# Kernel optimization log

Measured on AMD Instinct MI355X. Metric: run time of the kernel, lower is better.

Reference implementation:

```python
"""One layer of a hybrid causal decoder trunk (Griffin-style parallel merge).

Inputs:
  x          (BATCH, SEQ, D_MODEL) float32   residual stream
  c          (BATCH, D_MODEL)      float32   per-sequence conditioning vector
  positions  (BATCH, SEQ)          int32     absolute positions (rotary phases)
  + per-layer parameters stacked along a leading DEPTH axis, and a trunk-wide
    HGRN2 lower-bound table of shape (DEPTH + 1, HG_WIDTH).
Output:
  (BATCH, SEQ, D_MODEL)

Per layer:
  mixer sub-layer : adaLN(RMSNorm(x); c) -> ONE combined input projection whose
                    columns feed (a) MLA low-rank q / kv compression + decoupled
                    rotary key, (b) HGRN2 q / forget / input / output-gate heads,
                    (c) two per-channel sigmoid branch gates. Each branch is
                    projected to D_MODEL, gated, summed, then ONE output projection,
                    added through the adaLN residual gate.
  channel sub-layer: adaLN(RMSNorm(x); c) -> gated MLP with a causal depthwise
                    width-3 convolution between up-projection and activation,
                    added through the adaLN residual gate.
"""
import jax, jax.numpy as jnp
from jax import lax
import numpy as np

D_MODEL = 1024
BATCH = 8
SEQ = 4096
DEPTH = 1

MLA_HEADS = 8
NOPE_DIM = 64
ROPE_DIM = 32
QK_DIM = NOPE_DIM + ROPE_DIM
V_DIM = 64
Q_LORA = 512
KV_LORA = 256
ROPE_THETA = 10000.0
Q_BLOCK = 128
MLA_WIDTH = MLA_HEADS * V_DIM
HG_HEADS = 4
HG_KDIM = 128
HG_VDIM = 128
HG_WIDTH = HG_HEADS * HG_KDIM
HG_VWIDTH = HG_HEADS * HG_VDIM
CHUNK = 64
D_FF = 2816
CONV_W = 3
N_MOD = 6
EPS = 1e-6

IN_SPLITS = (Q_LORA, KV_LORA + ROPE_DIM, HG_WIDTH, HG_WIDTH, HG_VWIDTH, HG_VWIDTH, D_MODEL, D_MODEL)
IN_WIDTH = int(sum(IN_SPLITS))


def rms_norm(x, g):
    xf = x.astype(jnp.float32)
    y = xf * lax.rsqrt(jnp.mean(xf * xf, axis=-1, keepdims=True) + EPS)
    return (y * g.astype(jnp.float32)).astype(x.dtype)


def rope_tables(positions):
    inv_freq = ROPE_THETA ** (-jnp.arange(0, ROPE_DIM, 2, dtype=jnp.float32) / ROPE_DIM)
    ang = positions.astype(jnp.float32)[..., None] * inv_freq
    return jnp.cos(ang)[:, :, None, :], jnp.sin(ang)[:, :, None, :]


def rope_tail(t, cos, sin):
    """Rotary on the trailing ROPE_DIM channels of each head (half-split pairs)."""
    t_pass, t_rot = t[..., :NOPE_DIM], t[..., NOPE_DIM:]
    tf = t_rot.astype(jnp.float32)
    t1, t2 = tf[..., : ROPE_DIM // 2], tf[..., ROPE_DIM // 2:]
    rot = jnp.concatenate([t1 * cos - t2 * sin, t2 * cos + t1 * sin], axis=-1)
    return jnp.concatenate([t_pass, rot.astype(t.dtype)], axis=-1)


def causal_attention_blocked(q, k, v):
    """q,k: (B,S,H,QK_DIM), v: (B,S,H,V_DIM); causal softmax over 128-query blocks."""
    B, S, H, _ = q.shape
    nb = S // Q_BLOCK
    scale = 1.0 / float(np.sqrt(QK_DIM))
    qb = q.reshape(B, nb, Q_BLOCK, H, QK_DIM).transpose(1, 0, 2, 3, 4)
    k_pos = jnp.arange(S)

    def block(args):
        qi, i = args
        s = jnp.einsum('bqhd,bkhd->bhqk', qi, k).astype(jnp.float32) * scale
        q_pos = i * Q_BLOCK + jnp.arange(Q_BLOCK)
        mask = k_pos[None, :] <= q_pos[:, None]
        s = jnp.where(mask[None, None], s, -jnp.inf)
        p = jax.nn.softmax(s, axis=-1).astype(v.dtype)
        return jnp.einsum('bhqk,bkhd->bqhd', p, v)

    out = lax.map(block, (qb, jnp.arange(nb)))
    return out.transpose(1, 0, 2, 3, 4).reshape(B, S, H * V_DIM)


def mla_branch(c_q, c_kv_all, cos, sin, q_a_norm_g, w_uq, kv_a_norm_g, w_ukv, q_norm_g, k_norm_g):
    B, S, _ = c_q.shape
    c_q = rms_norm(c_q, q_a_norm_g)
    q = (c_q @ w_uq).reshape(B, S, MLA_HEADS, QK_DIM)
    c_kv, k_rope = c_kv_all[..., :KV_LORA], c_kv_all[..., KV_LORA:]
    c_kv = rms_norm(c_kv, kv_a_norm_g)
    kv = (c_kv @ w_ukv).reshape(B, S, MLA_HEADS, NOPE_DIM + V_DIM)
    k_nope, v = kv[..., :NOPE_DIM], kv[..., NOPE_DIM:]
    k_rope = jnp.broadcast_to(k_rope[:, :, None, :], (B, S, MLA_HEADS, ROPE_DIM))
    k = jnp.concatenate([k_nope, k_rope], axis=-1)
    q = rope_tail(rms_norm(q, q_norm_g), cos, sin)
    k = rope_tail(rms_norm(k, k_norm_g), cos, sin)
    return causal_attention_blocked(q, k, v)


def hgrn2_lower_bound(lb_table, layer):
    """Monotone in layer index: lb_l = sum_{j=1..l+1} softmax(lb_table, axis=0)_j."""
    cum = jnp.cumsum(jax.nn.softmax(lb_table.astype(jnp.float32), axis=0), axis=0)
    return cum[layer + 1] - cum[0]


def hgrn2_branch(q_pre, f_pre, i_in, g_pre, lb, out_norm_g):
    """Chunkwise HGRN2: S_t = diag(f_t) S_{t-1} + (1-f_t) i_t^T,  o_t = S_t^T q_t."""
    B, S, _ = q_pre.shape
    nc = S // CHUNK
    f32 = jnp.float32
    q = jax.nn.silu(q_pre.astype(f32)).reshape(B, S, HG_HEADS, HG_KDIM)
    f = lb + (1.0 - lb) * jax.nn.sigmoid(f_pre.astype(f32))
    log_f = jnp.log(f).reshape(B, S, HG_HEADS, HG_KDIM)
    k = (1.0 - f).reshape(B, S, HG_HEADS, HG_KDIM)
    v = i_in.astype(f32).reshape(B, S, HG_HEADS, HG_VDIM)

    def to_chunks(t):
        return t.reshape(B, nc, CHUNK, HG_HEADS, t.shape[-1]).transpose(1, 0, 3, 2, 4)

    tri = jnp.tril(jnp.ones((CHUNK, CHUNK), dtype=bool))[None, None, :, :, None]

    def step(state, inp):
        qc, kc, vc, lfc = inp
        b = jnp.cumsum(lfc, axis=2)
        inter = jnp.einsum('bhck,bhkv->bhcv', qc * jnp.exp(b), state)
        diff = b[:, :, :, None, :] - b[:, :, None, :, :]
        decay = jnp.exp(jnp.where(tri, diff, -jnp.inf))
        attn = jnp.einsum('bhtk,bhsk,bhtsk->bhts', qc, kc, decay)
        intra = jnp.einsum('bhts,bhsv->bhtv', attn, vc)
        b_last = b[:, :, -1:, :]
        new_state = (jnp.exp(b_last[:, :, 0, :])[..., None] * state
                     + jnp.einsum('bhsk,bhsv->bhkv', kc * jnp.exp(b_last - b), vc))
        return new_state, inter + intra

    state0 = jnp.zeros((B, HG_HEADS, HG_KDIM, HG_VDIM), f32)
    _, o = lax.scan(step, state0, (to_chunks(q), to_chunks(k), to_chunks(v), to_chunks(log_f)))
    o = o.transpose(1, 0, 3, 2, 4).reshape(B, S, HG_HEADS, HG_VDIM)
    o = rms_norm(o, out_norm_g) * jax.nn.silu(g_pre.astype(f32)).reshape(B, S, HG_HEADS, HG_VDIM)
    return o.reshape(B, S, HG_VWIDTH).astype(q_pre.dtype)


def causal_depthwise_conv(u, w, b):
    """u: (B,S,C); w: (CONV_W,C); y_t = b + sum_j w_j u_{t-(CONV_W-1)+j}."""
    S = u.shape[1]
    up = jnp.pad(u, ((0, 0), (CONV_W - 1, 0), (0, 0)))
    y = b
    for j in range(CONV_W):
        y = y + w[j] * up[:, j:j + S, :]
    return y


def setup_inputs(seed: int = 0) -> dict:
    key = jax.random.key(seed)
    ks = jax.random.split(key, 32)
    f32 = jnp.float32
    L = DEPTH

    def nrm(k, shape, scale):
        return jax.random.normal(k, shape, f32) * scale

    def gain(k, shape):
        return 1.0 + 0.02 * jax.random.normal(k, shape, f32)

    x = jax.random.normal(ks[0], (BATCH, SEQ, D_MODEL), f32)
    c = jax.random.normal(ks[1], (BATCH, D_MODEL), f32)
    offsets = jax.random.randint(ks[2], (BATCH, 1), 0, 1024, dtype=jnp.int32)
    positions = offsets + jnp.arange(SEQ, dtype=jnp.int32)[None, :]
    return {
        "x": x,
        "c": c,
        "positions": positions,
        "w_ada": nrm(ks[3], (L, D_MODEL, N_MOD * D_MODEL), 0.5 * D_MODEL ** -0.5),
        "b_ada": nrm(ks[4], (L, N_MOD * D_MODEL), 0.02),
        "norm1_g": gain(ks[5], (L, D_MODEL)),
        "w_in": nrm(ks[6], (L, D_MODEL, IN_WIDTH), D_MODEL ** -0.5),
        "q_a_norm_g": gain(ks[7], (L, Q_LORA)),
        "w_uq": nrm(ks[8], (L, Q_LORA, MLA_HEADS * QK_DIM), Q_LORA ** -0.5),
        "kv_a_norm_g": gain(ks[9], (L, KV_LORA)),
        "w_ukv": nrm(ks[10], (L, KV_LORA, MLA_HEADS * (NOPE_DIM + V_DIM)), KV_LORA ** -0.5),
        "q_norm_g": gain(ks[11], (L, QK_DIM)),
        "k_norm_g": gain(ks[12], (L, QK_DIM)),
        "hg_lower_bound": nrm(ks[13], (L + 1, HG_WIDTH), 0.5),
        "hg_out_norm_g": gain(ks[14], (L, HG_VDIM)),
        "w_branch_a": nrm(ks[15], (L, MLA_WIDTH, D_MODEL), MLA_WIDTH ** -0.5),
        "w_branch_b": nrm(ks[16], (L, HG_VWIDTH, D_MODEL), HG_VWIDTH ** -0.5),
        "w_out": nrm(ks[17], (L, D_MODEL, D_MODEL), D_MODEL ** -0.5),
        "norm2_g": gain(ks[18], (L, D_MODEL)),
        "w_up": nrm(ks[19], (L, D_MODEL, 2 * D_FF), D_MODEL ** -0.5),
        "conv_w": nrm(ks[20], (L, CONV_W, 2 * D_FF), CONV_W ** -0.5),
        "conv_b": nrm(ks[21], (L, 2 * D_FF), 0.02),
        "w_down": nrm(ks[22], (L, D_FF, D_MODEL), D_FF ** -0.5),
    }


def reference(x, c, positions, w_ada, b_ada, norm1_g, w_in, q_a_norm_g, w_uq, kv_a_norm_g,
              w_ukv, q_norm_g, k_norm_g, hg_lower_bound, hg_out_norm_g, w_branch_a,
              w_branch_b, w_out, norm2_g, w_up, conv_w, conv_b, w_down):
    cos, sin = rope_tables(positions)
    split_idx = np.cumsum(IN_SPLITS)[:-1].tolist()
    for l in range(DEPTH):
        mod = (c @ w_ada[l] + b_ada[l])[:, None, :]
        shift1, scale1, gate1, shift2, scale2, gate2 = jnp.split(mod, N_MOD, axis=-1)

        h = rms_norm(x, norm1_g[l]) * (1.0 + scale1) + shift1
        proj = h @ w_in[l]
        c_q, c_kv_all, hq, hf, hi, hg, ga, gb = jnp.split(proj, split_idx, axis=-1)

        y_a = mla_branch(c_q, c_kv_all, cos, sin, q_a_norm_g[l], w_uq[l], kv_a_norm_g[l],
                         w_ukv[l], q_norm_g[l], k_norm_g[l]) @ w_branch_a[l]
        lb = hgrn2_lower_bound(hg_lower_bound, l)
        y_b = hgrn2_branch(hq, hf, hi, hg, lb, hg_out_norm_g[l]) @ w_branch_b[l]

        merged = jax.nn.sigmoid(ga) * y_a + jax.nn.sigmoid(gb) * y_b
        x = x + gate1 * (merged @ w_out[l])

        h2 = rms_norm(x, norm2_g[l]) * (1.0 + scale2) + shift2
        up = causal_depthwise_conv(h2 @ w_up[l], conv_w[l], conv_b[l])
        u_gate, u_val = up[..., :D_FF], up[..., D_FF:]
        x = x + gate2 * ((jax.nn.silu(u_gate) * u_val) @ w_down[l])
    return x
```

## Files before the change

kernel.hip:

```cpp
#include <hip/hip_runtime.h>
#include <hip/hip_cooperative_groups.h>
#include <cstdio>
#include <cstdint>
#include <cmath>
namespace cg = cooperative_groups;
namespace pg8 {
#define PG8_LAS __attribute__((address_space(3)))
typedef unsigned short bf16_t;
typedef short bf16x8 __attribute__((ext_vector_type(8)));
typedef float f32x4 __attribute__((ext_vector_type(4)));
typedef unsigned u32x4 __attribute__((ext_vector_type(4)));
constexpr int BM = 256, BK = 64, HALF = 128, HTB = HALF * BK * 2  , STAGE_BYTES = 8 * HTB, NXCD = 8, WGM = 8;

__host__ __device__ __forceinline__ int lds_byte(int r, int c) { const int st = (r >> 4) * 2 + (c >> 5), rr = r & 15, cc = c & 31, ob = rr * 64 + cc * 2; return st * 1024 + (ob ^ (((ob >> 9) & 1) << 5)); }
__host__ __device__ __forceinline__ void stage_rc(int b, int& R, int& C) { const int st = b / 1024, sb = b % 1024, swz = sb ^ (((sb >> 9) & 1) << 5); R = (st >> 1) * 16 + swz / 64; C = (st & 1) * 32 + (swz % 64) / 2; }
__host__ __device__ __forceinline__ int perm32(int rho) { const int n = rho >> 4, i = rho & 15; return 8 * (i >> 2) + 4 * n + (i & 3); }

struct Unit { int pm, pn, kh; };
struct Gemm { const bf16_t* A; const bf16_t* Bt; int M, N, K, ldk; };

struct StaticOrder {
    int nM, nN, nwg, G, c;
    __host__ __device__ void init(int M, int N, int G_, int c_) { nM = M / BM; nN = N / BM; nwg = nM * nN; G = G_; c = c_; }
    __host__ __device__ bool next(int i, Unit& u) const {
// ... 131 lines not shown
        for (int ai = 0; ai < 2; ++ai) {
            unsigned long long wbv[4][2][2], wav[4][2][2];
#pragma unroll
            for (int m = 0; m < 4; ++m) { const size_t gro = gofs + (size_t)(row0 + ai * HALF + m * 16) * 512;
#pragma unroll
                for (int bj = 0; bj < 2; ++bj)
#pragma unroll
                    for (int n = 0; n < 2; ++n) { wbv[m][bj][n] = *(const unsigned long long*)(gb + gro + bj * HALF + 16 * n);
                        if (u.kh == 0) wav[m][bj][n] = *(const unsigned long long*)(ga + gro + bj * HALF + 16 * n); else wav[m][bj][n] = 0ull; } }
            asm volatile("" ::: "memory");
#pragma unroll
            for (int m = 0; m < 4; ++m) { const size_t off = (size_t)(row0 + ai * HALF + m * 16) * 1024 + col0;
#pragma unroll
                for (int bj = 0; bj < 2; ++bj)
#pragma unroll
                    for (int n = 0; n < 2; ++n) {
                        const unsigned long long wb = wbv[m][bj][n];
                        f32x4 eb;
                        eb[0] = __expf(-fmaxf(__uint_as_float((unsigned)(wb & 0xffffull) << 16), -60.f)); eb[1] = __expf(-fmaxf(__uint_as_float((unsigned)((wb >> 16) & 0xffffull) << 16), -60.f));
                        eb[2] = __expf(-fmaxf(__uint_as_float((unsigned)((wb >> 32) & 0xffffull) << 16), -60.f)); eb[3] = __expf(-fmaxf(__uint_as_float((unsigned)((wb >> 48) & 0xffffull) << 16), -60.f));
                        if (u.kh == 0) {
                            const unsigned long long wa = wav[m][bj][n];
                            f32x4 ea;
                            ea[0] = __expf(-__uint_as_float((unsigned)(wa & 0xffffull) << 16)); ea[1] = __expf(-__uint_as_float((unsigned)((wa >> 16) & 0xffffull) << 16));
                            ea[2] = __expf(-__uint_as_float((unsigned)((wa >> 32) & 0xffffull) << 16)); ea[3] = __expf(-__uint_as_float((unsigned)((wa >> 48) & 0xffffull) << 16));
#pragma unroll
                            for (int e_ = 0; e_ < 4; ++e_) acc[ai][bj][m][n][e_] *= (1.0f + eb[e_]) * __builtin_amdgcn_rcpf(1.0f + ea[e_]);
                        } else {
                            f32x4 o;
#pragma unroll
                            for (int e_ = 0; e_ < 4; ++e_) o[e_] = acc[ai][bj][m][n][e_] * __builtin_amdgcn_rcpf(1.0f + eb[e_]);
                            *(unsigned long long*)(merged + off + bj * HALF + 16 * n) = (unsigned long long)cvt_pk_bf16(o[0], o[1]) | ((unsigned long long)cvt_pk_bf16(o[2], o[3]) << 32);
                        } } }
        }
    }
};

__device__ __forceinline__ float dpp_shr1(float v) { return __builtin_bit_cast(float, __builtin_amdgcn_update_dpp(0, __builtin_bit_cast(int, v), 0x111, 0xf, 0xf, true)); }
struct EpiConvAct {
    static constexpr bool PERM = true, AFTER_DRAIN = false, ROWPERM = true;
    bf16_t* act; bf16_t* edge; const float* cw; const float* cb;
    __device__ __forceinline__ void operator()(const f32x4 (&acc)[2][2][4][2], const Unit& u, int wr, int wc, int fr, int fq) const {
        const int chl = wc * 32 + 8 * fq, ch0 = u.pn * 128 + chl, ucol = u.pn * 256 + chl;
#pragma unroll
        for (int n = 0; n < 2; ++n) {
            const f32x4 wg0 = *(const f32x4*)(cw + ch0 + 4 * n), wg1 = *(const f32x4*)(cw + 5632 + ch0 + 4 * n), wg2 = *(const f32x4*)(cw + 2 * 5632 + ch0 + 4 * n), bg = *(const f32x4*)(cb + ch0 + 4 * n);
            const f32x4 wv0 = *(const f32x4*)(cw + 2816 + ch0 + 4 * n), wv1 = *(const f32x4*)(cw + 5632 + 2816 + ch0 + 4 * n), wv2 = *(const f32x4*)(cw + 2 * 5632 + 2816 + ch0 + 4 * n), bv = *(const f32x4*)(cb + 2816 + ch0 + 4 * n);
#pragma unroll
            for (int ai = 0; ai < 2; ++ai) {
                const int stripe = u.pm * 4 + ai * 2 + wr;
                f32x4 pg1, pg2, pv1, pv2;
#pragma unroll
                for (int e = 0; e < 4; ++e) { pg1[e] = dpp_shr1(acc[ai][0][3][n][e]); pg2[e] = dpp_shr1(acc[ai][0][2][n][e]); pv1[e] = dpp_shr1(acc[ai][1][3][n][e]); pv2[e] = dpp_shr1(acc[ai][1][2][n][e]); }
                f32x4 yg[4], yv[4];
                yg[0] = bg + wg0 * pg2 + wg1 * pg1 + wg2 * acc[ai][0][0][n];
                yg[1] = bg + wg0 * pg1 + wg1 * acc[ai][0][0][n] + wg2 * acc[ai][0][1][n];
                yg[2] = bg + wg0 * acc[ai][0][0][n] + wg1 * acc[ai][0][1][n] + wg2 * acc[ai][0][2][n];
                yg[3] = bg + wg0 * acc[ai][0][1][n] + wg1 * acc[ai][0][2][n] + wg2 * acc[ai][0][3][n];
                yv[0] = bv + wv0 * pv2 + wv1 * pv1 + wv2 * acc[ai][1][0][n];
                yv[1] = bv + wv0 * pv1 + wv1 * acc[ai][1][0][n] + wv2 * acc[ai][1][1][n];
                yv[2] = bv + wv0 * acc[ai][1][0][n] + wv1 * acc[ai][1][1][n] + wv2 * acc[ai][1][2][n];
                yv[3] = bv + wv0 * acc[ai][1][1][n] + wv1 * acc[ai][1][2][n] + wv2 * acc[ai][1][3][n];
                bf16_t* arow = act + (size_t)(stripe * 64 + 4 * fr) * 2816 + ch0 + 4 * n;
#pragma unroll
                for (int m = 0; m < 4; ++m) { f32x4 o;
#pragma unroll
                    for (int e = 0; e < 4; ++e) o[e] = yg[m][e] * __builtin_amdgcn_rcpf(1.0f + __expf(-yg[m][e])) * yv[m][e];
                    *(unsigned long long*)(arow + (size_t)m * 2816) = (unsigned long long)cvt_pk_bf16(o[0], o[1]) | ((unsigned long long)cvt_pk_bf16(o[2], o[3]) << 32); }
                if (fr == 0 || fr == 15) {
                    const int m0 = (fr == 0) ? 0 : 2;
#pragma unroll
                    for (int mm = 0; mm < 2; ++mm)
#pragma unroll
                        for (int bj = 0; bj < 2; ++bj) { const f32x4 x = (fr == 0) ? acc[ai][bj][mm][n] : acc[ai][bj][2 + mm][n];
                            *(unsigned long long*)(edge + ((size_t)stripe * 4 + m0 + mm) * 5632 + ucol + bj * HALF + 4 * n) = (unsigned long long)cvt_pk_bf16(x[0], x[1]) | ((unsigned long long)cvt_pk_bf16(x[2], x[3]) << 32); }
                }
            }
        }
    }
};

struct EpiRowScale {
    static constexpr bool PERM = true, AFTER_DRAIN = false, ROWPERM = false;
    bf16_t* O; int ldc; const float* rs;
    __device__ __forceinline__ void operator()(const f32x4 (&acc)[2][2][4][2], const Unit& u, int wr, int wc, int fr, int fq) const {
        const int row0 = u.pm * BM + wr * 64 + fr, col0 = u.pn * BM + wc * 32 + 8 * fq;
#pragma unroll
        for (int ai = 0; ai < 2; ++ai)
#pragma unroll
            for (int m = 0; m < 4; ++m) { const int row = row0 + ai * HALF + m * 16; const float sc = rs[row]; bf16_t* rowp = O + (size_t)row * ldc + col0;
#pragma unroll
                for (int bj = 0; bj < 2; ++bj) { const f32x4 v0 = acc[ai][bj][m][0] * sc, v1 = acc[ai][bj][m][1] * sc;
                    u32x4 w; w.x = cvt_pk_bf16(v0[0], v0[1]); w.y = cvt_pk_bf16(v0[2], v0[3]); w.z = cvt_pk_bf16(v1[0], v1[1]); w.w = cvt_pk_bf16(v1[2], v1[3]);
                    *(u32x4*)(rowp + bj * HALF) = w; } }
    }
};
struct EpiColScale {
    static constexpr bool PERM = true, AFTER_DRAIN = false, ROWPERM = false;
    bf16_t* O; int ldc; const float* cs;
    __device__ __forceinline__ void operator()(const f32x4 (&acc)[2][2][4][2], const Unit& u, int wr, int wc, int fr, int fq) const {
        const int row0 = u.pm * BM + wr * 64 + fr, col0 = u.pn * BM + wc * 32 + 8 * fq;
        f32x4 sv[2][2];
#pragma unroll
        for (int bj = 0; bj < 2; ++bj)
#pragma unroll
            for (int n = 0; n < 2; ++n) sv[bj][n] = *(const f32x4*)(cs + col0 + bj * HALF + 4 * n);
#pragma unroll
        for (int ai = 0; ai < 2; ++ai)
#pragma unroll
            for (int m = 0; m < 4; ++m) { bf16_t* rowp = O + (size_t)(row0 + ai * HALF + m * 16) * ldc + col0;
#pragma unroll
                for (int bj = 0; bj < 2; ++bj) { const f32x4 v0 = acc[ai][bj][m][0] * sv[bj][0], v1 = acc[ai][bj][m][1] * sv[bj][1];
                    u32x4 w; w.x = cvt_pk_bf16(v0[0], v0[1]); w.y = cvt_pk_bf16(v0[2], v0[3]); w.z = cvt_pk_bf16(v1[0], v1[1]); w.w = cvt_pk_bf16(v1[2], v1[3]);
                    *(u32x4*)(rowp + bj * HALF) = w; } }
    }
};
template <class Epi, class Sched, bool ALIGN_EPI = false, bool SP2 = false>
__device__ __forceinline__ void gemm_phase(PG8_LAS unsigned char* lds, const Gemm g, const Sched& S, const Epi& E) {
    const int tid = threadIdx.x, wid = __builtin_amdgcn_readfirstlane(tid >> 6), lane = tid & 63, wr = wid >> 2, wc = wid & 3, fr = lane & 15, fq = lane >> 4;
    const int K = g.K, nt = K / BK, ldk = g.ldk ? g.ldk : g.K;
    unsigned voffA[2], voffB[2];
#pragma unroll
    for (int i = 0; i < 2; ++i) { int R, C; stage_rc(tid * 16 + i * 8192, R, C); const int Rb = Epi::PERM ? ((R & ~31) + perm32(R & 31)) : R;
        const int Ra = Epi::ROWPERM ? ((R & 64) | ((R & 15) << 2) | ((R >> 4) & 3)) : R;
        voffA[i] = (unsigned)(Ra * ldk + C) * 2u; voffB[i] = (unsigned)(Rb * ldk + C) * 2u; }
    const size_t kstep = (size_t)(BK * 2);
    const size_t hstep = (size_t)HALF * ldk * 2;
    const size_t tstep = 2 * hstep;
    const unsigned ldsw = (unsigned)wid * 1024u;
    const int aoff = lds_byte(wr * 64 + fr, fq * 8), boff = lds_byte(wc * 32 + fr, fq * 8);
#define PG8_SA(b, h) (((b) * 2 + (h)) * HTB)
#define PG8_SB(b, h) ((4 + (b) * 2 + (h)) * HTB)
#define PG8_STAGE(bufoff, gbase, voff) do { _Pragma("unroll") for (int _i = 0; _i < 2; ++_i) \
        __builtin_amdgcn_global_load_lds((const unsigned*)((const char*)(gbase) + (voff)[_i]), (PG8_LAS unsigned*)(lds + (bufoff) + ldsw + _i * 8192), 16, 0, 0); } while (0)
#define PG8_LDA(dst, b, h) do { _Pragma("unroll") for (int m = 0; m < 4; ++m) _Pragma("unroll") for (int k = 0; k < 2; ++k) dst[m][k] = *(const PG8_LAS bf16x8*)(lds + PG8_SA(b, h) + aoff + m * 2048 + k * 1024); } while (0)
#define PG8_LDB(dst, b, h) do { _Pragma("unroll") for (int n = 0; n < 2; ++n) _Pragma("unroll") for (int k = 0; k < 2; ++k) dst[n][k] = *(const PG8_LAS bf16x8*)(lds + PG8_SB(b, h) + boff + n * 2048 + k * 1024); } while (0)
#define PG8_MMA(ai, bj, At, Bt) do { __builtin_amdgcn_s_setprio(1); _Pragma("unroll") for (int m = 0; m < 4; ++m) _Pragma("unroll") for (int n = 0; n < 2; ++n) _Pragma("unroll") for (int k = 0; k < 2; ++k) \
        acc[ai][bj][m][n] = __builtin_amdgcn_mfma_f32_16x16x32_bf16(Bt[n][k], At[m][k], acc[ai][bj][m][n], 0, 0, 0); __builtin_amdgcn_s_setprio(0); } while (0)
#define PG8_WAIT_V(n) asm volatile("s_waitcnt vmcnt(" #n ")" ::: "memory")
#define PG8_WAIT_L(n) asm volatile("s_waitcnt lgkmcnt(" #n ")" ::: "memory")
#define PG8_BAR __builtin_amdgcn_s_barrier()
#define PG8_SCHED __builtin_amdgcn_sched_barrier(0)
    Unit cur, nxt; int ui = 0;
    if (!S.next(0, cur)) return;
    f32x4 acc[2][2][4][2];
#pragma unroll
    for (int a = 0; a < 2; ++a)
#pragma unroll
        for (int b = 0; b < 2; ++b)
#pragma unroll
            for (int m = 0; m < 4; ++m)
#pragma unroll
                for (int n = 0; n < 2; ++n) acc[a][b][m][n] = (f32x4){0.f, 0.f, 0.f, 0.f};
    bf16x8 At[4][2], B0[2][2], B1[2][2];
    const size_t khstep = (size_t)K * 2;
    const char* cA = (const char*)g.A + (size_t)cur.pm * tstep + cur.kh * khstep; const char* cB = (const char*)g.Bt + (size_t)cur.pn * tstep + cur.kh * khstep;
    S.a_ready(cur);
    if constexpr (SP2) {
        PG8_STAGE(PG8_SB(0, 0), cB, voffB); PG8_STAGE(PG8_SB(0, 1), cB + hstep, voffB); PG8_STAGE(PG8_SA(0, 0), cA, voffA); PG8_STAGE(PG8_SA(0, 1), cA + hstep, voffA);
        if (wr == 1) PG8_BAR;
        PG8_WAIT_V(2); PG8_BAR;
        PG8_STAGE(PG8_SB(1, 0), cB + kstep, voffB); PG8_STAGE(PG8_SA(1, 0), cA + kstep, voffA); PG8_STAGE(PG8_SB(1, 1), cB + hstep + kstep, voffB);
        PG8_WAIT_V(6); PG8_BAR;
    } else {
        PG8_STAGE(PG8_SB(0, 0), cB, voffB); PG8_STAGE(PG8_SA(0, 0), cA, voffA); PG8_STAGE(PG8_SB(0, 1), cB + hstep, voffB); PG8_STAGE(PG8_SA(0, 1), cA + hstep, voffA);
        if (wr == 1) PG8_BAR;
        PG8_WAIT_V(4); PG8_BAR;
        PG8_STAGE(PG8_SB(1, 0), cB + kstep, voffB); PG8_STAGE(PG8_SA(1, 0), cA + kstep, voffA); PG8_STAGE(PG8_SB(1, 1), cB + hstep + kstep, voffB);
        PG8_WAIT_V(6); PG8_BAR;
    }
    for (;;) {
        const bool has_next = S.next(ui + 1, nxt);
        const char* nA = has_next ? (const char*)g.A + (size_t)nxt.pm * tstep + nxt.kh * khstep : cA; const char* nB = has_next ? (const char*)g.Bt + (size_t)nxt.pn * tstep + nxt.kh * khstep : cB;
        for (int t = 0; t < nt; t += 2) {
            const bool last = (t == nt - 2);
            const char* a1 = cA + (size_t)(t + 1) * kstep;
            const char* a2 = last ? nA : cA + (size_t)(t + 2) * kstep; const char* b2 = last ? nB : cB + (size_t)(t + 2) * kstep;
            const char* a3 = a2 + kstep; const char* b3 = b2 + kstep;
            if (last && has_next) S.a_ready(nxt);
            if constexpr (SP2) {
            PG8_LDB(B0, 0, 0); PG8_LDB(B1, 0, 1); PG8_SCHED; PG8_LDA(At, 0, 0); PG8_STAGE(PG8_SA(1, 1), a1 + hstep, voffA);
            PG8_WAIT_V(8); PG8_WAIT_L(0); PG8_BAR; PG8_MMA(0, 0, At, B0); PG8_MMA(0, 1, At, B1); PG8_BAR; PG8_SCHED;
            PG8_LDA(At, 0, 1); PG8_STAGE(PG8_SB(0, 0), b2, voffB); PG8_STAGE(PG8_SB(0, 1), b2 + hstep, voffB); PG8_STAGE(PG8_SA(0, 0), a2, voffA);
            PG8_WAIT_V(8); PG8_WAIT_L(0); PG8_BAR; PG8_MMA(1, 0, At, B0); PG8_MMA(1, 1, At, B1); PG8_BAR; PG8_SCHED;
            PG8_LDB(B0, 1, 0); PG8_LDB(B1, 1, 1); PG8_SCHED; PG8_LDA(At, 1, 0); PG8_STAGE(PG8_SA(0, 1), a2 + hstep, voffA);
            PG8_WAIT_V(8); PG8_WAIT_L(0); PG8_BAR; PG8_MMA(0, 0, At, B0); PG8_MMA(0, 1, At, B1); PG8_BAR; PG8_SCHED;
            PG8_LDA(At, 1, 1); PG8_STAGE(PG8_SB(1, 0), b3, voffB); PG8_STAGE(PG8_SB(1, 1), b3 + hstep, voffB); PG8_STAGE(PG8_SA(1, 0), a3, voffA);
            PG8_WAIT_V(8); PG8_WAIT_L(0); PG8_BAR; PG8_MMA(1, 0, At, B0); PG8_MMA(1, 1, At, B1); PG8_BAR; PG8_SCHED;
            } else {
            PG8_LDB(B0, 0, 0); PG8_SCHED; PG8_LDA(At, 0, 0); PG8_STAGE(PG8_SA(1, 1), a1 + hstep, voffA);
            PG8_WAIT_L(8); PG8_BAR; PG8_WAIT_L(0); PG8_MMA(0, 0, At, B0); PG8_BAR; PG8_SCHED;
            PG8_LDB(B1, 0, 1); PG8_STAGE(PG8_SB(0, 0), b2, voffB);
            PG8_BAR; PG8_WAIT_L(0); PG8_MMA(0, 1, At, B1); PG8_BAR;
            PG8_LDA(At, 0, 1); PG8_STAGE(PG8_SA(0, 0), a2, voffA);
            PG8_BAR; PG8_WAIT_L(0); PG8_MMA(1, 0, At, B0); PG8_BAR; PG8_SCHED;
            PG8_STAGE(PG8_SB(0, 1), b2 + hstep, voffB);
            PG8_WAIT_V(6); PG8_BAR; PG8_MMA(1, 1, At, B1); PG8_BAR;
// ... 41 lines not shown

#define LAS __attribute__((address_space(3)))
typedef unsigned short bf16_t;
typedef short bf16x8 __attribute__((ext_vector_type(8)));
typedef float f32x4 __attribute__((ext_vector_type(4)));
typedef float f32x16 __attribute__((ext_vector_type(16)));
typedef unsigned u32x4 __attribute__((ext_vector_type(4)));
typedef unsigned u32x2 __attribute__((ext_vector_type(2)));

constexpr int T = 32768, DM = 1024, SEQ = 4096;
constexpr int NMOD = 6144, NPROJ = 5120, DFF = 2816, NUP = 5632;
constexpr int NTHR = 512;
constexpr size_t MiB = 1u << 20;
constexpr size_t SLAB = 32 * MiB;
constexpr size_t SLAB_EL = (size_t)T * 512;
constexpr size_t WS_BAR = 512 * 1024;
constexpr size_t WS_MOD = 0, WS_LB = 256 * 1024, WS_G = 1 * MiB, WS_RSQ = 2 * MiB, WS_RSKV = 3 * MiB;
constexpr size_t WS_WIN = 4 * MiB, WS_WUQ = 14 * MiB, WS_WUKV = 15 * MiB, WS_WA = 16 * MiB, WS_WB = 17 * MiB, WS_WOUT = 18 * MiB, WS_WUP = 20 * MiB, WS_WDOWN = 31 * MiB;
__host__ __device__ constexpr size_t SL(int i) { return (size_t)i * SLAB; }
constexpr size_t WS_UH = SL(2);
constexpr size_t WS_ACT = SL(2) + 192 * MiB;
constexpr size_t WS_NEED = 512 * MiB;
constexpr int LDS_BYTES = 147456;
constexpr int NPHASE = 17;

__device__ __forceinline__ float bf2f(unsigned short v) { return __uint_as_float((unsigned)v << 16); }
__device__ __forceinline__ float bflo(unsigned w) { return __uint_as_float(w << 16); }
__device__ __forceinline__ float bfhi(unsigned w) { return __uint_as_float(w & 0xffff0000u); }
typedef float f32x2_t __attribute__((ext_vector_type(2))); typedef __bf16 bf16x2_t __attribute__((ext_vector_type(2)));
__device__ __forceinline__ unsigned pk2(float lo, float hi) { f32x2_t v = {lo, hi}; bf16x2_t b = __builtin_convertvector(v, bf16x2_t); return __builtin_bit_cast(unsigned, b); }
__device__ __forceinline__ unsigned short f2bf(float f) { return (unsigned short)(pk2(f, 0.f) & 0xffffu); }
__device__ __forceinline__ float wave_sum(float v) {
#pragma unroll
    for (int o = 1; o < 64; o <<= 1) v += __shfl_xor(v, o);
    return v;
}
__device__ __forceinline__ float sigmoidf_(float x) { return __builtin_amdgcn_rcpf(1.0f + __expf(-x)); }
#define MFMA16(a, b, c) __builtin_amdgcn_mfma_f32_16x16x32_bf16((a), (b), (c), 0, 0, 0)
#define MFMA32(a, b, c) __builtin_amdgcn_mfma_f32_32x32x16_bf16((a), (b), (c), 0, 0, 0)

struct Args { const float* in[23]; float* out; unsigned char* ws; float invf[16]; int ph_lo, ph_hi; };

__device__ __forceinline__ int srccol(int mapid, int nd) {
    if (mapid == 0) return nd;
    if (mapid == 1) { if (nd < 800) return nd; if (nd < 1024) return -1; return nd - 224; }
    if (mapid == 3) return (nd >> 6) * 128 + (nd & 63);
    if (mapid == 4) return (nd >> 6) * 128 + 64 + (nd & 63);
    const int pn = nd >> 8, j = nd & 255; return (j < 128) ? (128 * pn + j) : (DFF + 128 * pn + (j - 128));
}
__device__ __forceinline__ void wt_item(const float* W, int K, int Nsrc, bf16_t* WT, int mapid, int item, int nblk, LAS unsigned short* tile, int ldk = 0, int kofs = 0, const float* kgain = nullptr) {
    if (ldk == 0) ldk = K;
    const int kb = item / nblk, nb = item % nblk, k0 = kb * 64, n0 = nb * 64;
    const int tid = threadIdx.x, n = tid & 63, kq = tid >> 6;
    const int sc = srccol(mapid, n0 + n);
#pragma unroll
    for (int i = 0; i < 8; ++i) { const int k = i * 8 + kq; float v = (sc >= 0) ? W[(size_t)(k0 + k) * Nsrc + sc] : 0.f; if (kgain) v *= kgain[k0 + k]; tile[n * 66 + k] = f2bf(v); }
    __syncthreads();
    { const int nn = tid >> 3, kc = tid & 7; const LAS unsigned* tp = (const LAS unsigned*)(tile + nn * 66 + kc * 8);
      u32x4 w; w[0] = tp[0]; w[1] = tp[1]; w[2] = tp[2]; w[3] = tp[3];
      *(u32x4*)(WT + (size_t)(n0 + nn) * ldk + kofs + k0 + kc * 8) = w; }
    __syncthreads();
}
__device__ __forceinline__ void p0_phase(const Args& a, LAS unsigned char* lds, int bid, int G) {
    unsigned char* ws = a.ws;
    const int tid = threadIdx.x, lane = tid & 63, wid = tid >> 6;
    for (int cgp = bid; cgp < 96; cgp += G) {
        LAS float* red = (LAS float*)lds;
        const float* c = a.in[1]; const float* w = a.in[3]; const int n = cgp * 64 + lane;
        float acc[8];
#pragma unroll
        for (int b = 0; b < 8; ++b) acc[b] = 0.f;
        for (int k = wid * 128; k < wid * 128 + 128; ++k) { const float wv = w[(size_t)k * NMOD + n];
#pragma unroll
            for (int b = 0; b < 8; ++b) acc[b] += c[b * DM + k] * wv; }
#pragma unroll
        for (int b = 0; b < 8; ++b) red[(wid * 8 + b) * 64 + lane] = acc[b];
        __syncthreads();
        { const int b = wid; float s = 0.f;
#pragma unroll
          for (int w8 = 0; w8 < 8; ++w8) s += red[(w8 * 8 + b) * 64 + lane];
          ((float*)(ws + WS_MOD))[b * NMOD + n] = s + a.in[4][n]; }
        __syncthreads();
    }
    if (bid == (96 % G)) { const float* t = a.in[13]; ((float*)(ws + WS_LB))[tid] = 1.0f / (1.0f + expf(t[tid] - t[512 + tid])); }
    LAS unsigned short* tile = (LAS unsigned short*)lds;
    constexpr int I0 = 16 * 80, I1 = 8 * 12, I2 = 4 * 8, I2b = 4 * 8, I3 = 8 * 16, I4 = 8 * 16, I5 = 16 * 16, I6 = 16 * 88, I7 = 44 * 16;
    constexpr int NIT = I0 + I1 + I2 + I2b + I3 + I4 + I5 + I6 + I7;
    for (int it = bid; it < NIT; it += G) {
        int r = it;
        if (r < I0) { wt_item(a.in[6], 1024, 4896, (bf16_t*)(ws + WS_WIN), 1, r, 80, tile); continue; } r -= I0;
        if (r < I1) { wt_item(a.in[8], 512, 768, (bf16_t*)(ws + WS_WUQ), 0, r, 12, tile, 0, 0, a.in[7]); continue; } r -= I1;
        if (r < I2) { wt_item(a.in[10], 256, 1024, (bf16_t*)(ws + WS_WUKV), 3, r, 8, tile, 512, 0, a.in[9]); continue; } r -= I2;
        if (r < I2b) { wt_item(a.in[10], 256, 1024, (bf16_t*)(ws + WS_WUKV + 512 * 1024), 4, r, 8, tile, 512, 0, a.in[9]); continue; } r -= I2b;
        if (r < I3) { wt_item(a.in[15], 512, 1024, (bf16_t*)(ws + WS_WA), 0, r, 16, tile, 1024, 0); continue; } r -= I3;
        if (r < I4) { wt_item(a.in[16], 512, 1024, (bf16_t*)(ws + WS_WA), 0, r, 16, tile, 1024, 512); continue; } r -= I4;
        if (r < I5) { wt_item(a.in[17], 1024, 1024, (bf16_t*)(ws + WS_WOUT), 0, r, 16, tile); continue; } r -= I5;
        if (r < I6) { wt_item(a.in[19], 1024, NUP, (bf16_t*)(ws + WS_WUP), 2, r, 88, tile); continue; } r -= I6;
        wt_item(a.in[22], DFF, 1024, (bf16_t*)(ws + WS_WDOWN), 0, r, 16, tile);
    }
}

template <bool IN_BF16> __device__ __forceinline__ void adaln_phase(const void* xin_, const float* g, const float* mod, int shift_off, int scale_off, bf16_t* out, int bid, int G) {
    const int lane = threadIdx.x & 63, wid = threadIdx.x >> 6;
    const int gw = bid * 8 + wid, NGW = G * 8;
    for (int m0 = 2 * gw; m0 < T; m0 += 2 * NGW) {
        f32x4 v[2][4]; float s[2] = {0.f, 0.f};
#pragma unroll
        for (int r = 0; r < 2; ++r) {
            if (IN_BF16) { const u32x2* xr = (const u32x2*)((const bf16_t*)xin_ + (size_t)(m0 + r) * DM) + lane;
#pragma unroll
                for (int j = 0; j < 4; ++j) { const u32x2 w = xr[64 * j]; v[r][j] = (f32x4){bflo(w[0]), bfhi(w[0]), bflo(w[1]), bfhi(w[1])}; } }
            else { const f32x4* xr = (const f32x4*)((const float*)xin_ + (size_t)(m0 + r) * DM) + lane;
#pragma unroll
                for (int j = 0; j < 4; ++j) v[r][j] = xr[64 * j]; } }
        const float* mb = mod + (m0 >> 12) * NMOD;
        f32x4 ga[4], sh[4];
#pragma unroll
        for (int j = 0; j < 4; ++j) { const int col = 4 * lane + 256 * j; const f32x4 gg = *(const f32x4*)(g + col), sc = *(const f32x4*)(mb + scale_off + col); sh[j] = *(const f32x4*)(mb + shift_off + col);
#pragma unroll
            for (int e = 0; e < 4; ++e) ga[j][e] = gg[e] * (1.0f + sc[e]); }
#pragma unroll
        for (int r = 0; r < 2; ++r)
#pragma unroll
            for (int j = 0; j < 4; ++j) s[r] += (v[r][j][0] * v[r][j][0] + v[r][j][1] * v[r][j][1]) + (v[r][j][2] * v[r][j][2] + v[r][j][3] * v[r][j][3]);
#pragma unroll
        for (int o = 1; o < 64; o <<= 1) { s[0] += __shfl_xor(s[0], o); s[1] += __shfl_xor(s[1], o); }
#pragma unroll
        for (int r = 0; r < 2; ++r) { const float rstd = rsqrtf(s[r] * (1.f / DM) + 1e-6f);
            u32x2* o8 = (u32x2*)(out + (size_t)(m0 + r) * DM) + lane;
#pragma unroll
            for (int j = 0; j < 4; ++j) { f32x4 h;
#pragma unroll
                for (int e = 0; e < 4; ++e) h[e] = v[r][j][e] * rstd * ga[j][e] + sh[j][e];
                u32x2 w; w[0] = pk2(h[0], h[1]); w[1] = pk2(h[2], h[3]); o8[64 * j] = w; } }
    }
}

__device__ __forceinline__ void lora_norm_phase(const Args& a, int bid, int G) {
    unsigned char* ws = a.ws;
    const bf16_t* cq = (const bf16_t*)(ws + SL(4)); const bf16_t* ckv = (const bf16_t*)(ws + SL(5));
    float* rsq = (float*)(ws + WS_RSQ); float* rskv = (float*)(ws + WS_RSKV);
    const int lane = threadIdx.x & 63, wid = threadIdx.x >> 6;
    const int gw = bid * 8 + wid, NGW = G * 8;
#pragma unroll 4
    for (int m = gw; m < T; m += NGW) {
        const u32x4 w = *(const u32x4*)(cq + (size_t)m * 512 + 8 * lane);
        u32x4 w2 = {0u, 0u, 0u, 0u};
        if (lane < 32) w2 = *(const u32x4*)(ckv + (size_t)m * 512 + 8 * lane);
        float s = 0.f, s2 = 0.f;
#pragma unroll
        for (int e = 0; e < 4; ++e) { const float v0 = bflo(w[e]), v1 = bfhi(w[e]), u0 = bflo(w2[e]), u1 = bfhi(w2[e]); s += v0 * v0 + v1 * v1; s2 += u0 * u0 + u1 * u1; }
#pragma unroll
        for (int o = 1; o < 64; o <<= 1) { s += __shfl_xor(s, o); s2 += __shfl_xor(s2, o); }
        if (lane == 0) { rsq[m] = rsqrtf(s * (1.f / 512.f) + 1e-6f); rskv[m] = rsqrtf(s2 * (1.f / 256.f) + 1e-6f); }
    }
}

__device__ __forceinline__ void h1_phase(const bf16_t* hq, const bf16_t* hf, const bf16_t* hi, bf16_t* qe_out, bf16_t* intra_out, const float* lb, bf16_t* Ub, float* G, LAS unsigned char* lds, int bid, int Gn) {
    LAS bf16_t* QA = (LAS bf16_t*)lds;
    LAS bf16_t* KD = QA + 4 * 64 * 136;
    LAS bf16_t* KET = KD + 64 * 136;
    LAS bf16_t* VT = KET + 128 * 72;
    LAS bf16_t* AT = VT + 128 * 72;
    LAS float* TOT = (LAS float*)(AT + 64 * 72);
    LAS bf16_t* ST = QA;
    const int tid = threadIdx.x, lane = tid & 63, wid = __builtin_amdgcn_readfirstlane(tid >> 6);
// ... 440 lines not shown
};

__device__ __forceinline__ XcdBarrier xcd_barrier_post(unsigned* bar, volatile LAS unsigned* st) {
    XcdBarrier b; b.bar = bar; b.x = xb_xcc_id(); b.st = st;
    if (threadIdx.x == 0) (void)xb_add(&bar[XB_XCNT(b.x)], 1u);
    return b;
}
__device__ __forceinline__ void xcd_barrier_complete(unsigned* bar, unsigned x, unsigned& nloc, unsigned& nx) {
    const unsigned G = gridDim.x * gridDim.y * gridDim.z;
    unsigned sum, cnt, mine, sp = 0u;
    for (;;) {
        sum = 0u; cnt = 0u; mine = 0u;
#pragma unroll
        for (unsigned j = 0; j < 16; ++j) { const unsigned c = xb_ld(&bar[XB_XCNT(j)]); sum += c; cnt += (c > 0u) ? 1u : 0u; mine = (j == x) ? c : mine; }
        if (sum == G) break;
        __builtin_amdgcn_s_sleep(1);
        if ((++sp & 255u) == 0u) { if (xb_ld(&bar[XB_TMO])) break; if (sp > XB_SPIN_CAP) { atomicAdd(&bar[XB_TMO], 1u); break; } }
    }
    nloc = mine > 0u ? mine : 1u; nx = cnt > 0u ? cnt : 1u;
}

__device__ __forceinline__ void xcd_barrier(const XcdBarrier& b) {
    asm volatile("s_waitcnt vmcnt(0)" ::: "memory");
    __syncthreads();
    if (threadIdx.x == 0) {
        unsigned* bar = b.bar;
        __builtin_amdgcn_s_waitcnt(0);
        unsigned nloc = b.st[0], nx = b.st[1];
        if (nloc == 0u) { xcd_barrier_complete(bar, b.x, nloc, nx); b.st[0] = nloc; b.st[1] = nx; }
        const unsigned old = xb_add(&bar[XB_XSUB(b.x)], 1u);
        const unsigned gen = old / nloc;
        if (old + 1u == (gen + 1u) * nloc) {
            __builtin_amdgcn_fence(__ATOMIC_RELEASE, "agent");
            asm volatile("s_waitcnt vmcnt(0)" ::: "memory");
            const unsigned og = xb_add(&bar[XB_TOP], 1u);
            const unsigned tg = og / nx;
            if (og + 1u == (tg + 1u) * nx) xb_add(&bar[XB_TOPGEN], 1u);
            else XB_SPIN(xb_ld(&bar[XB_TOPGEN]) == tg, bar);
            __builtin_amdgcn_fence(__ATOMIC_ACQUIRE, "agent");
            xb_add(&bar[XB_XGEN(b.x)], 1u);
            asm volatile("s_waitcnt vmcnt(0)" ::: "memory");
        } else {
            XB_SPIN(xb_ld(&bar[XB_XGEN(b.x)]) == gen, bar);
            __builtin_amdgcn_fence(__ATOMIC_ACQUIRE, "agent");
            asm volatile("s_waitcnt vmcnt(0)" ::: "memory");
        }
    }
    __syncthreads();
}


__global__ void __launch_bounds__(NTHR) mk_fwd(Args a) {
    extern __shared__ __attribute__((aligned(16))) unsigned char lds_raw[];
    LAS unsigned char* lds = (LAS unsigned char*)lds_raw;
    cg::grid_group grid = cg::this_grid();
    const int bid = blockIdx.x, G = gridDim.x;
    volatile LAS unsigned* xst = (volatile LAS unsigned*)(lds + LDS_BYTES - 64);
    if (threadIdx.x < 16) xst[threadIdx.x] = 0u;
    __syncthreads();
    XcdBarrier xbar = xcd_barrier_post((unsigned*)(a.ws + WS_BAR), xst);
    unsigned char* ws = a.ws;
    const float* mod = (const float*)(ws + WS_MOD);
#define WSB(off) ((bf16_t*)(ws + (off)))
#ifndef MK_PHMASK
#define MK_PHMASK 0x1ffff
#endif
#define PHON(n) (((MK_PHMASK) >> (n)) & 1)
    const int lo = a.ph_lo, hi = a.ph_hi;
#define IN(k) (PHON(k) && lo <= (k) && (k) < hi)
#define SEAM(k) do { if ((k) + 1 < hi) xcd_barrier(xbar); } while (0)
    if (a.ph_lo < 0) grid.sync();
#ifndef MK_DUP
#define MK_DUP 0
#endif
#ifndef MK_XSYNC
#define MK_XSYNC 0
#endif
#define DUPON(n) (((MK_DUP) >> (n)) & 1)
#define PHASE(k, ...) if (IN(k)) { { __VA_ARGS__ } if (DUPON(k)) { __VA_ARGS__ } SEAM(k); }
    for (int xs_ = 0; xs_ < MK_XSYNC; ++xs_) grid.sync();
    PHASE(0,  p0_phase(a, lds, bid, G); )
    PHASE(1,  adaln_phase<false>(a.in[0], a.in[5], mod, 0, 1024, WSB(SL(2)), bid, G); )
    PHASE(2,  pg8::Gemm g{WSB(SL(2)), WSB(WS_WIN), T, NPROJ, 1024}; pg8::StaticOrder S; S.init(T, NPROJ, G, bid);
                 pg8::EpiBf16<0> E{WSB(SL(4)), 512, nullptr, 512, SLAB_EL, 1.f};
                 pg8::gemm_phase<pg8::EpiBf16<0>, pg8::StaticOrder, true, true>(lds, g, S, E); )
    PHASE(3,  lora_norm_phase(a, bid, G); if (DUPON(17)) lora_norm_phase(a, bid, G);
                 h1_phase(WSB(SL(6)), WSB(SL(7)), WSB(SL(8)), WSB(SL(6)), WSB(SL(7)), (const float*)(ws + WS_LB), WSB(SL(14)), (float*)(ws + WS_G), lds, bid, G);
                 if (DUPON(21)) h1_phase(WSB(SL(6)), WSB(SL(7)), WSB(SL(8)), (bf16_t*)a.out, (bf16_t*)a.out + SLAB_EL, (const float*)(ws + WS_LB), (bf16_t*)a.out + 2 * SLAB_EL, (float*)(ws + 40 * MiB), lds, bid, G); )
    PHASE(4,  { pg8::Gemm g{WSB(SL(4)), WSB(WS_WUQ), T, 768, 512}; pg8::StaticOrder S; S.init(T, 768, G, bid);
                 pg8::EpiRowScale E{(bf16_t*)a.out, 768, (const float*)(ws + WS_RSQ)};
                 pg8::gemm_phase<pg8::EpiRowScale, pg8::StaticOrder, true, true>(lds, g, S, E); }
               { pg8::Gemm g{WSB(SL(5)), WSB(WS_WUKV), T, 512, 256, 512}; pg8::StaticOrder S; S.init(T, 512, G, bid);
                 pg8::EpiRowScale E{WSB(SL(2)), 512, (const float*)(ws + WS_RSKV)};
                 pg8::gemm_phase<pg8::EpiRowScale, pg8::StaticOrder, true, true>(lds, g, S, E); }
               { pg8::Gemm g{WSB(WS_WUKV + 512 * 1024), WSB(SL(5)), 512, T, 256, 512}; pg8::StaticOrder S; S.init(512, T, G, bid);
                 pg8::EpiColScale E{WSB(SL(8)), T, (const float*)(ws + WS_RSKV)};
                 pg8::gemm_phase<pg8::EpiColScale, pg8::StaticOrder, true, true>(lds, g, S, E); } )
    PHASE(6,  qk_prep_phase(a, bid, G); if (DUPON(18)) qk_prep_phase(a, bid, G);
                 h2_phase(WSB(SL(14)), (const float*)(ws + WS_G), bid, G); )
    PHASE(7,  const bf16_t* Q = WSB(SL(3)); const bf16_t* K = (const bf16_t*)((unsigned char*)a.out + 64 * MiB); const bf16_t* Vt = WSB(SL(8)); bf16_t* O = (bf16_t*)a.out;
                 float mfix; { const int ln = threadIdx.x & 63; float gqm = fmaxf(fabsf(a.in[11][ln]), fabsf(a.in[11][64 + (ln & 31)])), gkm = fmaxf(fabsf(a.in[12][ln]), fabsf(a.in[12][64 + (ln & 31)]));
                     for (int o = 1; o < 64; o <<= 1) { gqm = fmaxf(gqm, __shfl_xor(gqm, o)); gkm = fmaxf(gkm, __shfl_xor(gkm, o)); }
                     mfix = 14.135f * 1.02f * gqm * gkm; }
                 const bool fix = mfix <= 40.f;
                 for (int rep = 0; rep < (DUPON(19) ? 2 : 1); ++rep) {
                 if (fix) { if (G == 256) { const int bh = bid >> 2, s = bid & 3; attn_unit64(Q, K, Vt, O, bh, 7 - s, mfix, lds); attn_unit64(Q, K, Vt, O, bh, s, mfix, lds); }
                            else { for (int j = bid; j < 512; j += G) attn_unit64(Q, K, Vt, O, j >> 3, 7 - (j & 7), mfix, lds); } }
                 else if (G == 256) { const int bh = bid >> 2, s = bid & 3;
                     for (int i = 0; i < 4; ++i) { const int qb = (i == 0) ? (15 - s) : (i == 1) ? (8 + s) : (i == 2) ? (7 - s) : s; attn_unit<false>(Q, K, Vt, O, bh, qb, mfix, lds); } }
                 else { for (int j = bid; j < 1024; j += G) attn_unit<false>(Q, K, Vt, O, j >> 4, 15 - (j & 15), mfix, lds); }
                 }
                 for (int j = bid; j < 512; j += G) h3_unit(j, WSB(SL(6)), WSB(SL(7)), WSB(SL(14)), WSB(SL(9)), a.in[14], (bf16_t*)a.out);
                 if (DUPON(20)) { for (int j = bid; j < 512; j += G) h3_unit(j, WSB(SL(6)), WSB(SL(7)), WSB(SL(14)), WSB(SL(9)), a.in[14], (bf16_t*)a.out); } )
    PHASE(8,  pg8::Gemm g{(const bf16_t*)a.out, WSB(WS_WA), T, 1024, 512, 1024}; pg8::PairOrder S; S.init(T, 1024, G, bid);
                 pg8::EpiBranchPair E{WSB(SL(10)), WSB(SL(12)), WSB(SL(2)), SLAB_EL};
                 pg8::gemm_phase<pg8::EpiBranchPair, pg8::PairOrder, true, true>(lds, g, S, E); )
    PHASE(10,  pg8::Gemm g{WSB(SL(2)), WSB(WS_WOUT), T, 1024, 1024}; pg8::StaticOrder S; S.init(T, 1024, G, bid);
                  pg8::EpiResGate<false, true> E{a.in[0], WSB(SL(14)), mod + 2048};
                  pg8::gemm_phase<pg8::EpiResGate<false, true>, pg8::StaticOrder, true, true>(lds, g, S, E); )
    PHASE(11,  adaln_phase<true>(WSB(SL(14)), a.in[18], mod, 3072, 4096, (bf16_t*)a.out, bid, G); )
    PHASE(12,  pg8::Gemm g{(const bf16_t*)a.out, WSB(WS_WUP), T, NUP, 1024}; pg8::StaticOrder S; S.init(T, NUP, G, bid);
                  pg8::EpiConvAct E{WSB(WS_ACT), WSB(WS_UH), a.in[20], a.in[21]};
                  pg8::gemm_phase<pg8::EpiConvAct, pg8::StaticOrder, true, true>(lds, g, S, E); )
    PHASE(13,  conv_fix_phase(a, bid, G); )
    PHASE(16,  pg8::Gemm g{WSB(WS_ACT), WSB(WS_WDOWN), T, 1024, DFF}; pg8::StaticOrder S; S.init(T, 1024, G, bid);
                  pg8::EpiResGate<true, false> E{WSB(SL(14)), a.out, mod + 5120};
                  pg8::gemm_phase<pg8::EpiResGate<true, false>, pg8::StaticOrder, true, true>(lds, g, S, E); )
#undef IN
#undef SEAM
#undef PHASE
#undef WSB
}

#ifndef MK_MULTI
#define MK_MULTI 0
#endif
extern "C" void kernel_launch(void* const* d_in, const int* in_sizes, int n_in, void* d_out, int out_size, void* d_ws, size_t ws_size, hipStream_t stream) {
    static int grid = 0;
    if (grid == 0) {
        if (n_in != 23 || out_size != T * DM || ws_size < WS_NEED) { fprintf(stderr, "kernel_launch: unexpected shapes (n_in %d out %d ws %zu)\n", n_in, out_size, ws_size); grid = -1; return; }
        int dev = 0, cus = 0, per_cu = 0;
        hipGetDevice(&dev); hipDeviceGetAttribute(&cus, hipDeviceAttributeMultiprocessorCount, dev);
        hipFuncSetAttribute((const void*)mk_fwd, hipFuncAttributeMaxDynamicSharedMemorySize, LDS_BYTES);
        hipOccupancyMaxActiveBlocksPerMultiprocessor(&per_cu, (const void*)mk_fwd, NTHR, LDS_BYTES);
        if (per_cu < 1) { fprintf(stderr, "kernel_launch: occupancy query says %d blocks per CU\n", per_cu); per_cu = 1; }
        (void)hipGetLastError();
        grid = cus * per_cu;
    }
    if (grid < 0) return;
    if (hipMemsetAsync((char*)d_ws + WS_BAR, 0, XCD_BAR_WORDS * 4, stream) != hipSuccess) { fprintf(stderr, "kernel_launch: memset failed\n"); return; }
    Args a{};
    for (int i = 0; i < 23; ++i) a.in[i] = (const float*)d_in[i];
    a.out = (float*)d_out; a.ws = (unsigned char*)d_ws;
    for (int i = 0; i < 16; ++i) a.invf[i] = powf(10000.0f, -(float)(2 * i) / 32.0f);
#if MK_MULTI
    for (int ph = 0; ph < NPHASE; ++ph) { a.ph_lo = ph; a.ph_hi = ph + 1; hipLaunchKernelGGL(mk_fwd, dim3(grid), dim3(NTHR), LDS_BYTES, stream, a); }
#else
    a.ph_lo = 0; a.ph_hi = NPHASE;
    void* args[] = {&a};
    hipError_t e = hipLaunchCooperativeKernel((const void*)mk_fwd, dim3(grid), dim3(NTHR), args, LDS_BYTES, stream);
    if (e != hipSuccess) fprintf(stderr, "cooperative launch failed: %s (grid %d)\n", hipGetErrorString(e), grid);
#endif
}
```

Baseline: 1.664 ms.

## Fuse LoRA RMSNorm statistics into input-projection GEMM epilogue via atomics

Removes the separate lora_norm_phase pass over the q/kv compressed activations. The input-projection GEMM epilogue now accumulates per-row sums of squares into global buffers with atomic adds, and the up-projection epilogues compute rsqrt from those sums on the fly. This saves one read pass over the c_q and c_kv slabs. In exchange it adds atomics, a zeroing loop in phase 0, and a sum-of-squares taken on fp32 accumulators rather than the stored bf16 values.

```diff
diff --git a/kernel.hip b/kernel.hip
--- a/kernel.hip
+++ b/kernel.hip
@@ -237,13 +237,13 @@
 
 struct EpiRowScale {
     static constexpr bool PERM = true, AFTER_DRAIN = false, ROWPERM = false;
-    bf16_t* O; int ldc; const float* rs;
+    bf16_t* O; int ldc; const float* rs; float inv_n;
     __device__ __forceinline__ void operator()(const f32x4 (&acc)[2][2][4][2], const Unit& u, int wr, int wc, int fr, int fq) const {
         const int row0 = u.pm * BM + wr * 64 + fr, col0 = u.pn * BM + wc * 32 + 8 * fq;
 #pragma unroll
         for (int ai = 0; ai < 2; ++ai)
 #pragma unroll
-            for (int m = 0; m < 4; ++m) { const int row = row0 + ai * HALF + m * 16; const float sc = rs[row]; bf16_t* rowp = O + (size_t)row * ldc + col0;
+            for (int m = 0; m < 4; ++m) { const int row = row0 + ai * HALF + m * 16; const float sc = rsqrtf(rs[row] * inv_n + 1e-6f); bf16_t* rowp = O + (size_t)row * ldc + col0;
 #pragma unroll
                 for (int bj = 0; bj < 2; ++bj) { const f32x4 v0 = acc[ai][bj][m][0] * sc, v1 = acc[ai][bj][m][1] * sc;
                     u32x4 w; w.x = cvt_pk_bf16(v0[0], v0[1]); w.y = cvt_pk_bf16(v0[2], v0[3]); w.z = cvt_pk_bf16(v1[0], v1[1]); w.w = cvt_pk_bf16(v1[2], v1[3]);
@@ -252,22 +252,51 @@
 };
 struct EpiColScale {
     static constexpr bool PERM = true, AFTER_DRAIN = false, ROWPERM = false;
-    bf16_t* O; int ldc; const float* cs;
+    bf16_t* O; int ldc; const float* cs; float inv_n;
     __device__ __forceinline__ void operator()(const f32x4 (&acc)[2][2][4][2], const Unit& u, int wr, int wc, int fr, int fq) const {
         const int row0 = u.pm * BM + wr * 64 + fr, col0 = u.pn * BM + wc * 32 + 8 * fq;
-        f32x4 sv[2][2];
-#pragma unroll
-        for (int bj = 0; bj < 2; ++bj)
-#pragma unroll
-            for (int n = 0; n < 2; ++n) sv[bj][n] = *(const f32x4*)(cs + col0 + bj * HALF + 4 * n);
+#pragma unroll
+        for (int bj = 0; bj < 2; ++bj) {
+            f32x4 s0 = *(const f32x4*)(cs + col0 + bj * HALF), s1 = *(const f32x4*)(cs + col0 + bj * HALF + 4);
+#pragma unroll
+            for (int e_ = 0; e_ < 4; ++e_) { s0[e_] = rsqrtf(s0[e_] * inv_n + 1e-6f); s1[e_] = rsqrtf(s1[e_] * inv_n + 1e-6f); }
+#pragma unroll
+            for (int ai = 0; ai < 2; ++ai)
+#pragma unroll
+                for (int m = 0; m < 4; ++m) { const f32x4 v0 = acc[ai][bj][m][0] * s0, v1 = acc[ai][bj][m][1] * s1;
+                    u32x4 w; w.x = cvt_pk_bf16(v0[0], v0[1]); w.y = cvt_pk_bf16(v0[2], v0[3]); w.z = cvt_pk_bf16(v1[0], v1[1]); w.w = cvt_pk_bf16(v1[2], v1[3]);
+                    *(u32x4*)(O + (size_t)(row0 + ai * HALF + m * 16) * ldc + col0 + bj * HALF) = w; }
+        }
+    }
+};
+
+struct EpiProj {
+    static constexpr bool PERM = true, AFTER_DRAIN = false, ROWPERM = false;
+    bf16_t* O; size_t slab_elems; float* ssq_q; float* ssq_kv;
+    __device__ __forceinline__ void operator()(const f32x4 (&acc)[2][2][4][2], const Unit& u, int wr, int wc, int fr, int fq) const {
+        const int row0 = u.pm * BM + wr * 64 + fr, col0 = (u.pn & 1) * 256 + wc * 32 + 8 * fq;
+        bf16_t* base = O + (size_t)(u.pn >> 1) * slab_elems;
 #pragma unroll
         for (int ai = 0; ai < 2; ++ai)
 #pragma unroll
-            for (int m = 0; m < 4; ++m) { bf16_t* rowp = O + (size_t)(row0 + ai * HALF + m * 16) * ldc + col0;
-#pragma unroll
-                for (int bj = 0; bj < 2; ++bj) { const f32x4 v0 = acc[ai][bj][m][0] * sv[bj][0], v1 = acc[ai][bj][m][1] * sv[bj][1];
+            for (int m = 0; m < 4; ++m) { bf16_t* rowp = base + (size_t)(row0 + ai * HALF + m * 16) * 512 + col0;
+#pragma unroll
+                for (int bj = 0; bj < 2; ++bj) { const f32x4 v0 = acc[ai][bj][m][0], v1 = acc[ai][bj][m][1];
                     u32x4 w; w.x = cvt_pk_bf16(v0[0], v0[1]); w.y = cvt_pk_bf16(v0[2], v0[3]); w.z = cvt_pk_bf16(v1[0], v1[1]); w.w = cvt_pk_bf16(v1[2], v1[3]);
                     *(u32x4*)(rowp + bj * HALF) = w; } }
+        if (u.pn <= 2) {
+            float* dst = (u.pn < 2) ? ssq_q : ssq_kv;
+#pragma unroll
+            for (int ai = 0; ai < 2; ++ai)
+#pragma unroll
+                for (int m = 0; m < 4; ++m) { float s = 0.f;
+#pragma unroll
+                    for (int bj = 0; bj < 2; ++bj)
+#pragma unroll
+                        for (int n = 0; n < 2; ++n) { const f32x4 x = acc[ai][bj][m][n]; s += (x[0] * x[0] + x[1] * x[1]) + (x[2] * x[2] + x[3] * x[3]); }
+                    s += __shfl_xor(s, 16); s += __shfl_xor(s, 32);
+                    if (fq == 0) __hip_atomic_fetch_add(dst + row0 + ai * HALF + m * 16, s, __ATOMIC_RELAXED, __HIP_MEMORY_SCOPE_AGENT); }
+        }
     }
 };
 template <class Epi, class Sched, bool ALIGN_EPI = false, bool SP2 = false>
@@ -475,6 +504,7 @@
           ((float*)(ws + WS_MOD))[b * NMOD + n] = s + a.in[4][n]; }
         __syncthreads();
     }
+    for (int i = bid * NTHR + tid; i < T; i += G * NTHR) { ((float*)(ws + WS_RSQ))[i] = 0.f; ((float*)(ws + WS_RSKV))[i] = 0.f; }
     if (bid == (96 % G)) { const float* t = a.in[13]; ((float*)(ws + WS_LB))[tid] = 1.0f / (1.0f + expf(t[tid] - t[512 + tid])); }
     LAS unsigned short* tile = (LAS unsigned short*)lds;
     constexpr int I0 = 16 * 80, I1 = 8 * 12, I2 = 4 * 8, I2b = 4 * 8, I3 = 8 * 16, I4 = 8 * 16, I5 = 16 * 16, I6 = 16 * 88, I7 = 44 * 16;
@@ -1081,19 +1111,19 @@
     PHASE(0,  p0_phase(a, lds, bid, G); )
     PHASE(1,  adaln_phase<false>(a.in[0], a.in[5], mod, 0, 1024, WSB(SL(2)), bid, G); )
     PHASE(2,  pg8::Gemm g{WSB(SL(2)), WSB(WS_WIN), T, NPROJ, 1024}; pg8::StaticOrder S; S.init(T, NPROJ, G, bid);
-                 pg8::EpiBf16<0> E{WSB(SL(4)), 512, nullptr, 512, SLAB_EL, 1.f};
-                 pg8::gemm_phase<pg8::EpiBf16<0>, pg8::StaticOrder, true, true>(lds, g, S, E); )
-    PHASE(3,  lora_norm_phase(a, bid, G); if (DUPON(17)) lora_norm_phase(a, bid, G);
+                 pg8::EpiProj E{WSB(SL(4)), SLAB_EL, (float*)(ws + WS_RSQ), (float*)(ws + WS_RSKV)};
+                 pg8::gemm_phase<pg8::EpiProj, pg8::StaticOrder, true, true>(lds, g, S, E); )
+    PHASE(3,
                  h1_phase(WSB(SL(6)), WSB(SL(7)), WSB(SL(8)), WSB(SL(6)), WSB(SL(7)), (const float*)(ws + WS_LB), WSB(SL(14)), (float*)(ws + WS_G), lds, bid, G);
                  if (DUPON(21)) h1_phase(WSB(SL(6)), WSB(SL(7)), WSB(SL(8)), (bf16_t*)a.out, (bf16_t*)a.out + SLAB_EL, (const float*)(ws + WS_LB), (bf16_t*)a.out + 2 * SLAB_EL, (float*)(ws + 40 * MiB), lds, bid, G); )
     PHASE(4,  { pg8::Gemm g{WSB(SL(4)), WSB(WS_WUQ), T, 768, 512}; pg8::StaticOrder S; S.init(T, 768, G, bid);
-                 pg8::EpiRowScale E{(bf16_t*)a.out, 768, (const float*)(ws + WS_RSQ)};
+                 pg8::EpiRowScale E{(bf16_t*)a.out, 768, (const float*)(ws + WS_RSQ), 1.f / 512.f};
                  pg8::gemm_phase<pg8::EpiRowScale, pg8::StaticOrder, true, true>(lds, g, S, E); }
                { pg8::Gemm g{WSB(SL(5)), WSB(WS_WUKV), T, 512, 256, 512}; pg8::StaticOrder S; S.init(T, 512, G, bid);
-                 pg8::EpiRowScale E{WSB(SL(2)), 512, (const float*)(ws + WS_RSKV)};
+                 pg8::EpiRowScale E{WSB(SL(2)), 512, (const float*)(ws + WS_RSKV), 1.f / 256.f};
                  pg8::gemm_phase<pg8::EpiRowScale, pg8::StaticOrder, true, true>(lds, g, S, E); }
                { pg8::Gemm g{WSB(WS_WUKV + 512 * 1024), WSB(SL(5)), 512, T, 256, 512}; pg8::StaticOrder S; S.init(512, T, G, bid);
-                 pg8::EpiColScale E{WSB(SL(8)), T, (const float*)(ws + WS_RSKV)};
+                 pg8::EpiColScale E{WSB(SL(8)), T, (const float*)(ws + WS_RSKV), 1.f / 256.f};
                  pg8::gemm_phase<pg8::EpiColScale, pg8::StaticOrder, true, true>(lds, g, S, E); } )
     PHASE(6,  qk_prep_phase(a, bid, G); if (DUPON(18)) qk_prep_phase(a, bid, G);
                  h2_phase(WSB(SL(14)), (const float*)(ws + WS_G), bid, G); )
```

New measurement: 1.657 ms. About the same (-0.4%).
